# Performance work log

Measured on AMD Instinct MI355X. Metric: run time of the kernel, lower is better.

## Reference

```python
"""Two-layer hybrid streaming encoder trunk, one inference step serving two request groups that share all weights.

Each layer:
  x += W_out( concat[ RG-LRU group (512), short gated conv group (256), chunked spatial-gating MLP group (256) ] )
       where all groups read slices of ONE combined input projection of RMSNorm(x)
  x += CrossAttn_4heads( RMSNorm(x), memory K/V )
  x += ConvFFN( RMSNorm(x) )   (gated MLP, causal depthwise conv width 3 on the gate branch)
Final RMSNorm.

Inputs:
  x_prompt (BATCH, SEQ, D_MODEL), x_sample (DEC_BATCH, DEC_SEQ, D_MODEL), mem_prompt (BATCH, 256, D_MODEL)
  cache_mem_k, cache_mem_v (DEPTH, DEC_BATCH, 256, 4, 256)
  state_conv_a (DEPTH, DEC_BATCH, 3, 512)     last 3 pre-conv rows of the RG-LRU branch
  state_h_a    (DEPTH, DEC_BATCH, 512)        RG-LRU hidden state
  state_conv_b (DEPTH, DEC_BATCH, 2, 256)     last 2 rows of C*(W_in x) of the short-conv mixer
  state_conv_ffn (DEPTH, DEC_BATCH, 2, D_FF)  last 2 up-projected gate rows of the ConvFFN
  followed by the weights.
Output tuple:
  (y_prompt (BATCH, SEQ, D_MODEL), y_sample (DEC_BATCH, DEC_SEQ, D_MODEL),
   new_conv_a_prompt (DEPTH, BATCH, 3, 512), new_h_a_prompt (DEPTH, BATCH, 512),
   new_conv_b_prompt (DEPTH, BATCH, 2, 256), new_conv_ffn_prompt (DEPTH, BATCH, 2, D_FF),
   new_mem_k_prompt, new_mem_v_prompt (DEPTH, BATCH, 256, 4, 256),
   new_conv_a_sample (DEPTH, DEC_BATCH, 3, 512), new_h_a_sample (DEPTH, DEC_BATCH, 512),
   new_conv_b_sample (DEPTH, DEC_BATCH, 2, 256), new_conv_ffn_sample (DEPTH, DEC_BATCH, 2, D_FF),
   new_v_chunk_sample (DEPTH, DEC_BATCH, DEC_SEQ, 256))
"""
import jax, jax.numpy as jnp
from jax import lax

D_MODEL = 1024
BATCH = 8
SEQ = 4096
DEPTH = 2
DEC_BATCH = 8
DEC_SEQ = 32

D_MIX = D_MODEL
A_WIDTH = D_MIX // 2
A_HEADS = 8
A_HD = A_WIDTH // A_HEADS
A_CONV = 4
RG_C = 8.0
B_WIDTH = D_MIX // 4
B_CONV = 3
C_WIDTH = D_MIX // 4
C_HEADS = 4
C_HD = C_WIDTH // C_HEADS
MLP_CHUNK = 128
N_MEM = 256
X_HEADS = 4
X_HD = D_MODEL // X_HEADS
D_FF = ((8 * D_MODEL // 3 + 127) // 128) * 128
FFN_CONV = 3
EPS = 1e-6
IN_COLS = 2 * A_WIDTH + 3 * B_WIDTH + 2 * C_WIDTH
SPLITS = (A_WIDTH, 2 * A_WIDTH, 2 * A_WIDTH + B_WIDTH, 2 * A_WIDTH + 2 * B_WIDTH,
          2 * A_WIDTH + 3 * B_WIDTH, 2 * A_WIDTH + 3 * B_WIDTH + C_WIDTH)


def rms_norm(x, g):
    x32 = x.astype(jnp.float32)
    y = x32 * lax.rsqrt(jnp.mean(x32 * x32, axis=-1, keepdims=True) + EPS)
    return (y * g.astype(jnp.float32)).astype(x.dtype)


def group_rms_norm(x, g):
    bsz, t, _ = x.shape
    xg = x.reshape(bsz, t, C_HEADS, C_HD).astype(jnp.float32)
    y = xg * lax.rsqrt(jnp.mean(xg * xg, axis=-1, keepdims=True) + EPS)
    return (y.reshape(bsz, t, C_WIDTH) * g.astype(jnp.float32)).astype(x.dtype)


def causal_dwconv(x, prev, w):
    width = w.shape[0]
    t = x.shape[1]
    xp = jnp.concatenate([prev.astype(x.dtype), x], axis=1)
    y = xp[:, 0:t] * w[0]
    for k in range(1, width):
        y = y + xp[:, k:k + t] * w[k]
    return y, xp[:, t:]


def rg_lru(x, h0, w_r, b_r, w_i, b_i, lam):
    bsz, t, _ = x.shape
    f32 = jnp.float32
    x32 = x.astype(f32)
    xh = x32.reshape(bsz, t, A_HEADS, A_HD)
    r = jax.nn.sigmoid(jnp.einsum('bthi,hij->bthj', xh, w_r.astype(f32)).reshape(bsz, t, A_WIDTH) + b_r.astype(f32))
    gi = jax.nn.sigmoid(jnp.einsum('bthi,hij->bthj', xh, w_i.astype(f32)).reshape(bsz, t, A_WIDTH) + b_i.astype(f32))
    log_a = -RG_C * r * jax.nn.softplus(-lam.astype(f32))
    a = jnp.exp(log_a)
    b = jnp.sqrt(-jnp.expm1(2.0 * log_a)) * (gi * x32)
    b = b.at[:, 0].add(a[:, 0] * h0.astype(f32))

    def combine(left, right):
        a_l, b_l = left
        a_r, b_rr = right
        return a_l * a_r, a_r * b_l + b_rr

    _, h = lax.associative_scan(combine, (a, b), axis=1)
    return h.astype(x.dtype), h[:, -1].astype(x.dtype)


def chunk_spatial_gate(u, v, w_s, b_s):
    bsz, t, _ = v.shape
    L = min(t, MLP_CHUNK)
    n = t // L
    mask = jnp.tril(jnp.ones((L, L), dtype=bool))
    w = jnp.where(mask, w_s[:, :L, :L], 0)
    vc = v.reshape(bsz, n, L, C_HEADS, C_HD)
    bias = jnp.transpose(b_s[:, :L])[None, None, :, :, None]
    mixed = jnp.einsum('hts,bnshc->bnthc', w, vc) + bias
    return u * mixed.reshape(bsz, t, C_WIDTH)


def memory_kv(mem, w_k, w_v):
    bsz, m, _ = mem.shape
    k = (mem @ w_k).reshape(bsz, m, X_HEADS, X_HD)
    v = (mem @ w_v).reshape(bsz, m, X_HEADS, X_HD)
    return k, v


def cross_attend(xn, k, v, w_q, w_o):
    bsz, t, _ = xn.shape
    f32 = jnp.float32
    q = (xn @ w_q).reshape(bsz, t, X_HEADS, X_HD)
    s = jnp.einsum('bthd,bmhd->bhtm', q.astype(f32), k.astype(f32)) * (X_HD ** -0.5)
    p = jax.nn.softmax(s, axis=-1)
    o = jnp.einsum('bhtm,bmhd->bthd', p, v.astype(f32)).astype(xn.dtype)
    return o.reshape(bsz, t, D_MODEL) @ w_o


def trunk_layer(x, mem_k, mem_v, conv_a_prev, h_prev, conv_b_prev, ffn_prev, lp):
    xn = rms_norm(x, lp['g_mix'])
    z = xn @ lp['w_in']
    xa, ga, xb, gb, gc, uc, vc = jnp.split(z, SPLITS, axis=-1)
    xa, conv_a_new = causal_dwconv(xa, conv_a_prev, lp['conv_a_w'])
    xa = xa + lp['conv_a_b']
    ha, h_new = rg_lru(xa, h_prev, lp['w_rg'], lp['b_rg'], lp['w_ig'], lp['b_ig'], lp['lam'])
    y_a = jax.nn.gelu(ga) * ha
    zb, conv_b_new = causal_dwconv(gc * xb, conv_b_prev, lp['conv_b_w'])
    y_b = gb * zb
    uc = jax.nn.gelu(uc)
    vc = group_rms_norm(jax.nn.gelu(vc), lp['g_v'])
    y_c = chunk_spatial_gate(uc, vc, lp['w_s'], lp['b_s'])
    x = x + jnp.concatenate([y_a, y_b, y_c], axis=-1) @ lp['w_out']
    x = x + cross_attend(rms_norm(x, lp['g_x']), mem_k, mem_v, lp['w_q'], lp['w_o'])
    gu = rms_norm(x, lp['g_ffn']) @ lp['w_up']
    g, u = jnp.split(gu, 2, axis=-1)
    g, ffn_new = causal_dwconv(g, ffn_prev, lp['conv_f_w'])
    x = x + (jax.nn.silu(g) * u) @ lp['w_down']
    return x, conv_a_new, h_new, conv_b_new, ffn_new, vc


def setup_inputs(seed: int = 0) -> dict:
    key = jax.random.key(seed)
    ks = iter(jax.random.split(key, 40))

    def nrm(shape, scale):
        return jax.random.normal(next(ks), shape, jnp.float32) * scale

    def gain(shape):
        return 1.0 + nrm(shape, 0.05)

    u = jax.random.uniform(next(ks), (DEPTH, A_WIDTH), jnp.float32, minval=0.9, maxval=0.999)
    a_base = u ** (1.0 / RG_C)
    lam = jnp.log(a_base) - jnp.log1p(-a_base)
    return {
        "x_prompt": nrm((BATCH, SEQ, D_MODEL), 1.0),
        "x_sample": nrm((DEC_BATCH, DEC_SEQ, D_MODEL), 1.0),
        "mem_prompt": nrm((BATCH, N_MEM, D_MODEL), 1.0),
        "cache_mem_k": nrm((DEPTH, DEC_BATCH, N_MEM, X_HEADS, X_HD), 1.0),
        "cache_mem_v": nrm((DEPTH, DEC_BATCH, N_MEM, X_HEADS, X_HD), 1.0),
        "state_conv_a": nrm((DEPTH, DEC_BATCH, A_CONV - 1, A_WIDTH), 1.0),
        "state_h_a": nrm((DEPTH, DEC_BATCH, A_WIDTH), 0.5),
        "state_conv_b": nrm((DEPTH, DEC_BATCH, B_CONV - 1, B_WIDTH), 1.0),
        "state_conv_ffn": nrm((DEPTH, DEC_BATCH, FFN_CONV - 1, D_FF), 1.0),
        "g_mix": gain((DEPTH, D_MODEL)),
        "w_in": nrm((DEPTH, D_MODEL, IN_COLS), D_MODEL ** -0.5),
        "conv_a_w": nrm((DEPTH, A_CONV, A_WIDTH), A_CONV ** -0.5),
        "conv_a_b": nrm((DEPTH, A_WIDTH), 0.02),
        "w_rg": nrm((DEPTH, A_HEADS, A_HD, A_HD), A_HD ** -0.5),
        "b_rg": nrm((DEPTH, A_WIDTH), 0.02),
        "w_ig": nrm((DEPTH, A_HEADS, A_HD, A_HD), A_HD ** -0.5),
        "b_ig": nrm((DEPTH, A_WIDTH), 0.02),
        "lam": lam,
        "conv_b_w": nrm((DEPTH, B_CONV, B_WIDTH), B_CONV ** -0.5),
        "g_v": gain((DEPTH, C_WIDTH)),
        "w_s": nrm((DEPTH, C_HEADS, MLP_CHUNK, MLP_CHUNK), 0.5 * MLP_CHUNK ** -0.5),
        "b_s": 1.0 + nrm((DEPTH, C_HEADS, MLP_CHUNK), 0.1),
        "w_out": nrm((DEPTH, D_MIX, D_MODEL), D_MIX ** -0.5),
        "g_x": gain((DEPTH, D_MODEL)),
        "w_q": nrm((DEPTH, D_MODEL, D_MODEL), D_MODEL ** -0.5),
        "w_k": nrm((DEPTH, D_MODEL, D_MODEL), D_MODEL ** -0.5),
        "w_v": nrm((DEPTH, D_MODEL, D_MODEL), D_MODEL ** -0.5),
        "w_o": nrm((DEPTH, D_MODEL, D_MODEL), D_MODEL ** -0.5),
        "g_ffn": gain((DEPTH, D_MODEL)),
        "w_up": nrm((DEPTH, D_MODEL, 2 * D_FF), D_MODEL ** -0.5),
        "conv_f_w": nrm((DEPTH, FFN_CONV, D_FF), FFN_CONV ** -0.5),
        "w_down": nrm((DEPTH, D_FF, D_MODEL), D_FF ** -0.5),
        "g_final": gain((D_MODEL,)),
    }


def reference(x_prompt, x_sample, mem_prompt, cache_mem_k, cache_mem_v, state_conv_a, state_h_a,
              state_conv_b, state_conv_ffn, g_mix, w_in, conv_a_w, conv_a_b, w_rg, b_rg, w_ig, b_ig,
              lam, conv_b_w, g_v, w_s, b_s, w_out, g_x, w_q, w_k, w_v, w_o, g_ffn, w_up, conv_f_w,
              w_down, g_final):
    bp = x_prompt.shape[0]
    xp, xs = x_prompt, x_sample
    p_ca, p_h, p_cb, p_cf, p_mk, p_mv = [], [], [], [], [], []
    s_ca, s_h, s_cb, s_cf, s_vc = [], [], [], [], []
    for l in range(DEPTH):
        lp = dict(g_mix=g_mix[l], w_in=w_in[l], conv_a_w=conv_a_w[l], conv_a_b=conv_a_b[l],
                  w_rg=w_rg[l], b_rg=b_rg[l], w_ig=w_ig[l], b_ig=b_ig[l], lam=lam[l],
                  conv_b_w=conv_b_w[l], g_v=g_v[l], w_s=w_s[l], b_s=b_s[l], w_out=w_out[l],
                  g_x=g_x[l], w_q=w_q[l], w_o=w_o[l], g_ffn=g_ffn[l], w_up=w_up[l],
                  conv_f_w=conv_f_w[l], w_down=w_down[l])
        mk, mv = memory_kv(mem_prompt, w_k[l], w_v[l])
        dt = xp.dtype
        xp, ca, hh, cb, cf, _ = trunk_layer(
            xp, mk, mv,
            jnp.zeros((bp, A_CONV - 1, A_WIDTH), dt), jnp.zeros((bp, A_WIDTH), dt),
            jnp.zeros((bp, B_CONV - 1, B_WIDTH), dt), jnp.zeros((bp, FFN_CONV - 1, D_FF), dt), lp)
        p_ca.append(ca); p_h.append(hh); p_cb.append(cb); p_cf.append(cf); p_mk.append(mk); p_mv.append(mv)
        xs, ca2, hh2, cb2, cf2, vc2 = trunk_layer(
            xs, cache_mem_k[l], cache_mem_v[l], state_conv_a[l], state_h_a[l],
            state_conv_b[l], state_conv_ffn[l], lp)
        s_ca.append(ca2); s_h.append(hh2); s_cb.append(cb2); s_cf.append(cf2); s_vc.append(vc2)
    y_prompt = rms_norm(xp, g_final)
    y_sample = rms_norm(xs, g_final)
    return (y_prompt, y_sample,
            jnp.stack(p_ca), jnp.stack(p_h), jnp.stack(p_cb), jnp.stack(p_cf), jnp.stack(p_mk), jnp.stack(p_mv),
            jnp.stack(s_ca), jnp.stack(s_h), jnp.stack(s_cb), jnp.stack(s_cf), jnp.stack(s_vc))
```

## Files before the change

### kernel.hip

```cpp
#include <hip/hip_runtime.h>
#include <hip/hip_cooperative_groups.h>
#include <cstdio>
#include <cstdint>
namespace cg = cooperative_groups;
#ifndef PROBE
#define PROBE 0
#endif

#define LAS __attribute__((address_space(3)))
typedef unsigned short bf16_t;
typedef short bf16x8 __attribute__((ext_vector_type(8)));
typedef float f32x4 __attribute__((ext_vector_type(4)));
typedef float f32x2 __attribute__((ext_vector_type(2)));
typedef unsigned u32x4 __attribute__((ext_vector_type(4)));
typedef unsigned u32x2 __attribute__((ext_vector_type(2)));

constexpr int D = 1024, BP = 8, SEQ = 4096, BS = 8, TS = 32, DEPTH = 2;
constexpr int MP = BP * SEQ, MS = BS * TS, MT = MP + MS;
constexpr int INC = 2304, DFF = 2816, NMEM = 256, AW = 512, BW = 256, CW = 256;
constexpr int Z_XA = 0, Z_GA = 512, Z_XB = 1024, Z_GB = 1280, Z_GC = 1536, Z_UC = 1792, Z_VC = 2048;
constexpr float EPS = 1e-6f;
constexpr int NWAVES = 8, NTHREADS = 512;

constexpr size_t O_YP = 0, O_YS = O_YP + (size_t)MP * D, O_CAP = O_YS + (size_t)MS * D, O_HAP = O_CAP + DEPTH * BP * 3 * AW,
                 O_CBP = O_HAP + DEPTH * BP * AW, O_CFP = O_CBP + DEPTH * BP * 2 * BW, O_MKP = O_CFP + DEPTH * BP * 2 * DFF,
                 O_MVP = O_MKP + (size_t)DEPTH * BP * NMEM * D, O_CAS = O_MVP + (size_t)DEPTH * BP * NMEM * D, O_HAS = O_CAS + DEPTH * BS * 3 * AW,
                 O_CBS = O_HAS + DEPTH * BS * AW, O_CFS = O_CBS + DEPTH * BS * 2 * BW, O_VCS = O_CFS + DEPTH * BS * 2 * DFF,
                 O_END = O_VCS + DEPTH * BS * TS * CW;

constexpr size_t MiB = 1u << 20;
constexpr size_t WS_WIN = 0, WS_WOUT = 5 * MiB, WS_WQ = 7 * MiB, WS_WK = 9 * MiB, WS_WV = 11 * MiB, WS_WO = 13 * MiB, WS_WUP = 15 * MiB, WS_WDN = 26 * MiB;
constexpr size_t WS_MEMB = 32 * MiB, WS_KBP = 36 * MiB, WS_VTP = 40 * MiB, WS_KBS = 44 * MiB, WS_VTS = 48 * MiB, WS_WST = 52 * MiB, WS_GT = WS_WST + 131072, WS_AGG = 53 * MiB, WS_SS = 54 * MiB + 256 * 1024, WS_BAR = 55 * MiB + 512 * 1024;
constexpr size_t WS_XN = 56 * MiB, WS_BIG = 121 * MiB;
constexpr size_t B_Z = WS_BIG, B_HLOC = WS_BIG + 146 * MiB, B_PCUM = WS_BIG + 211 * MiB, B_Y = WS_BIG + 276 * MiB;
constexpr size_t B_Q = WS_BIG, B_P = WS_BIG + 65 * MiB, B_O = WS_BIG + 130 * MiB, B_PS = WS_BIG + 195 * MiB;
constexpr size_t B_GU = WS_BIG;
constexpr size_t B_GUS = WS_BIG + 200 * MiB;
constexpr size_t B_SBG = WS_BIG + 204 * MiB, B_SBU = WS_BIG + 207 * MiB, B_SBL = WS_BIG + 210 * MiB;
constexpr size_t WS_END = WS_BIG + (size_t)MT * 2 * DFF * 2;
constexpr size_t WS_SSP = 476 * MiB;
static_assert(WS_END <= WS_SSP && WS_SSP + (size_t)7 * MT * 64 <= 512 * MiB, "workspace");
static_assert(WS_XN + (size_t)MT * D * 2 <= WS_BIG, "xn");

constexpr int LDS_RING = 131072, LDS_EX = LDS_RING, LDS_MISC = LDS_EX + 8192, LDS_BYTES = 147456;

enum { I_XP = 0, I_XS, I_MEM, I_CK, I_CV, I_SCA, I_SHA, I_SCB, I_SCF, I_GMIX, I_WIN, I_CAW, I_CAB, I_WRG, I_BRG, I_WIG, I_BIG, I_LAM, I_CBW, I_GV, I_WS, I_BSS,
       I_WOUT, I_GX, I_WQ, I_WK, I_WV, I_WO, I_GFFN, I_WUP, I_CFW, I_WDN, I_GFIN, N_IN };

struct Args { const float* in[N_IN]; float* out; unsigned char* ws; };

__device__ __forceinline__ unsigned f2bf(float f) { unsigned u = __builtin_bit_cast(unsigned, f); return (u + 0x7fffu + ((u >> 16) & 1u)) >> 16; }
__device__ __forceinline__ unsigned pk2(float lo, float hi) { return f2bf(lo) | (f2bf(hi) << 16); }
__device__ __forceinline__ float bf2f(unsigned v) { return __builtin_bit_cast(float, v << 16); }
__device__ __forceinline__ float bflo(unsigned w) { return __builtin_bit_cast(float, w << 16); }
__device__ __forceinline__ float bfhi(unsigned w) { return __builtin_bit_cast(float, w & 0xffff0000u); }
__device__ __forceinline__ unsigned cvt_pk_bf16(float lo, float hi) { unsigned r; asm volatile("v_cvt_pk_bf16_f32 %0, %1, %2" : "=v"(r) : "v"(lo), "v"(hi)); return r; }
__device__ __forceinline__ float fexp(float x) { return __builtin_amdgcn_exp2f(x * 1.4426950408889634f); }
__device__ __forceinline__ float sigm(float x) { return __builtin_amdgcn_rcpf(1.0f + fexp(-x)); }
__device__ __forceinline__ float gelu_t(float x) { const float u = 0.7978845608028654f * (x + 0.044715f * x * x * x); return x * sigm(2.0f * u); }
__device__ __forceinline__ float silu(float x) { return x * sigm(x); }
__device__ __forceinline__ float shx(float v, int m, int lane) { return __builtin_bit_cast(float, __builtin_amdgcn_ds_bpermute((lane ^ m) << 2, __builtin_bit_cast(int, v))); }
__device__ __forceinline__ float wave_sum(float v, int lane) {
#pragma unroll
    for (int o = 1; o < 64; o <<= 1) v += shx(v, o, lane);
    return v;
}
#define LDS_WAIT() asm volatile("s_waitcnt lgkmcnt(0)" ::: "memory")
__device__ __forceinline__ float ss_rstd(f32x4 p) { return 1.0f / sqrtf(((p[0] + p[1]) + (p[2] + p[3])) * (1.f / 1024.f) + 1e-6f); }
__device__ __forceinline__ int opaque_tid(int wave_s) { int l; asm volatile("v_mbcnt_lo_u32_b32 %0, -1, 0\n\tv_mbcnt_hi_u32_b32 %0, -1, %0" : "=v"(l)); return wave_s * 64 + l; }

namespace pg8 {
constexpr int BM = 256, BK = 64, HALF = 128, HTB = HALF * BK * 2, NXCD = 8, WGM = 8;
__device__ __forceinline__ int lds_byte(int r, int c) { const int st = (r >> 4) * 2 + (c >> 5), rr = r & 15, cc = c & 31, ob = rr * 64 + cc * 2; return st * 1024 + (ob ^ (((ob >> 9) & 1) << 5)); }
__device__ __forceinline__ void stage_rc(int b, int& R, int& C) { const int st = b / 1024, sb = b % 1024, swz = sb ^ (((sb >> 9) & 1) << 5); R = (st >> 1) * 16 + swz / 64; C = (st & 1) * 32 + (swz % 64) / 2; }
__device__ __forceinline__ int perm32(int rho) { const int n = rho >> 4, i = rho & 15; return 8 * (i >> 2) + 4 * n + (i & 3); }
// ... 289 lines not shown
            PG8_WAIT_V(8); PG8_WAIT_L(0); PG8_BAR; PG8_MMA(1, 0, At, B0); PG8_MMA(1, 1, At, B1); PG8_BAR; PG8_SCHED;
        }
        if constexpr (ALIGN_EPI) { if (wr == 0) PG8_BAR; }
        E(acc, cur, wr, wc, fr, fq, lds);
        if (!has_next) break;
#pragma unroll
        for (int a = 0; a < 2; ++a)
#pragma unroll
            for (int b = 0; b < 2; ++b)
#pragma unroll
                for (int m = 0; m < 4; ++m)
#pragma unroll
                    for (int n = 0; n < 2; ++n) acc[a][b][m][n] = (f32x4){0.f, 0.f, 0.f, 0.f};
        cur = nxt; cA = nA; cB = nB; ++ui;
        if constexpr (ALIGN_EPI) { if (wr == 1) PG8_BAR; }
    }
    PG8_WAIT_V(0);
    if constexpr (!ALIGN_EPI) { if (wr == 0) PG8_BAR; }
    PG8_BAR;
#undef PG8_SA
#undef PG8_SB
#undef PG8_STAGE
#undef PG8_LDA
#undef PG8_LDB
#undef PG8_MMA
#undef PG8_WAIT_V
#undef PG8_WAIT_L
#undef PG8_BAR
#undef PG8_SCHED
}
}

struct KVSched {
    int c, G; const char* ws;
    __device__ __forceinline__ bool next(int i, pg8::Unit& u) const {
        const int L = i * G + c; if (c < 0 || L >= 96) return false;
        const int kind = L >> 5, r = L & 31;
        if (kind < 2) { u.pm = kind * 16 + (r >> 2); u.pn = r & 3; } else { u.pm = 32 + (r >> 3); u.pn = r & 7; }
        return true;
    }
    __device__ __forceinline__ size_t offA(const pg8::Unit& u) const { const int kind = u.pm >> 4, pm = u.pm & 15; int k2 = (kind == 2); asm volatile("" : "+v"(k2));
        return (size_t)ws + WS_MEMB + (size_t)k2 * (WS_WV - WS_MEMB) + (size_t)pm * 256 * 1024 * 2; }
    __device__ __forceinline__ size_t offB(const pg8::Unit& u) const { const int kind = u.pm >> 4; int k1 = (kind == 1), k2 = (kind == 2); asm volatile("" : "+v"(k1), "+v"(k2));
        return (size_t)ws + WS_WK + (size_t)k1 * (WS_WV - WS_WK) + (size_t)k2 * (WS_MEMB - WS_WK) + (size_t)u.pn * 256 * 1024 * 2; }
};


#define XB_TMO      128
#define XB_XCNT(j)  (256  + 64 * (j))
#define XB_XSUB(j)  (1280 + 64 * (j))
#define XB_XGEN(j)  (2304 + 64 * (j))
#define XB_TOP      3328
#define XB_TOPGEN   3392
#define XCD_BAR_WORDS 3456
#define XB_SPIN_CAP (1u << 22)
__device__ __forceinline__ unsigned xb_ld(unsigned* p)              { return __hip_atomic_load(p, __ATOMIC_RELAXED, __HIP_MEMORY_SCOPE_AGENT); }
__device__ __forceinline__ unsigned xb_add(unsigned* p, unsigned v) { return __hip_atomic_fetch_add(p, v, __ATOMIC_RELAXED, __HIP_MEMORY_SCOPE_AGENT); }
__device__ __forceinline__ unsigned xb_xcc_id() { return (unsigned)__builtin_amdgcn_s_getreg((3 << 11) | 20) & 0xFu; }
#define XB_SPIN(cond, bar) do { unsigned _sp = 0; while (cond) { __builtin_amdgcn_s_sleep(1); \
    if ((++_sp & 255u) == 0u) { if (xb_ld(&(bar)[XB_TMO])) break; if (_sp > XB_SPIN_CAP) { atomicAdd(&(bar)[XB_TMO], 1u); break; } } } } while (0)
struct XcdBarrier { unsigned* bar; unsigned x; volatile LAS unsigned* st; };
__device__ __forceinline__ void xcd_barrier_complete(unsigned* bar, unsigned x, unsigned& nloc, unsigned& nx) {
    const unsigned G = gridDim.x * gridDim.y * gridDim.z;
    unsigned sum, cnt, mine, sp = 0u;
    for (;;) {
        sum = 0u; cnt = 0u; mine = 0u;
#pragma unroll
        for (unsigned j = 0; j < 16; ++j) { const unsigned c = xb_ld(&bar[XB_XCNT(j)]); sum += c; cnt += (c > 0u) ? 1u : 0u; mine = (j == x) ? c : mine; }
        if (sum == G) break;
        __builtin_amdgcn_s_sleep(1);
        if ((++sp & 255u) == 0u) { if (xb_ld(&bar[XB_TMO])) break; if (sp > XB_SPIN_CAP) { atomicAdd(&bar[XB_TMO], 1u); break; } }
    }
    nloc = mine > 0u ? mine : 1u; nx = cnt > 0u ? cnt : 1u;
}
__device__ __forceinline__ void xcd_barrier(const XcdBarrier& b) {
    asm volatile("s_waitcnt vmcnt(0)" ::: "memory");
    __syncthreads();
// ... 35 lines not shown
    }
    LDS_WAIT();
    const int c = lane & 7;
#pragma unroll
    for (int j = 0; j < 4; ++j) { const int n = (lane >> 3) + 8 * j; const LAS float* s = scr + (8 * c) * 33 + n;
        u32x4 o; o.x = pk2(s[0 * 33], s[1 * 33]); o.y = pk2(s[2 * 33], s[3 * 33]); o.z = pk2(s[4 * 33], s[5 * 33]); o.w = pk2(s[6 * 33], s[7 * 33]);
        int drow = n0 + n; if (gu) { const int up = drow >= gu, f = up ? drow - gu : drow; drow = ((f >> 7) << 8) + (up << 7) + (f & 127); }
        *(u32x4*)(WT + (size_t)drow * K + k0 + 8 * c) = o; }
    LDS_WAIT();
}

__device__ __forceinline__ void first_rows(const float* Xp, const float* Xs, bf16_t* XNo, float* ss, int gw, int NGW, int lane) {
    for (int m0 = gw; m0 < MT; m0 += 2 * NGW) {
        const int m1 = m0 + NGW; const bool two = m1 < MT; const int mb = two ? m1 : m0;
        const f32x4* xa = (const f32x4*)(m0 < MP ? Xp + (size_t)m0 * D : Xs + (size_t)(m0 - MP) * D) + lane;
        const f32x4* xb = (const f32x4*)(mb < MP ? Xp + (size_t)mb * D : Xs + (size_t)(mb - MP) * D) + lane;
        f32x4 va[4], vb[4]; float sa = 0.f, sb = 0.f;
#pragma unroll
        for (int j = 0; j < 4; ++j) { va[j] = xa[64 * j]; vb[j] = xb[64 * j]; }
#pragma unroll
        for (int j = 0; j < 4; ++j) { sa += (va[j].x * va[j].x + va[j].y * va[j].y) + (va[j].z * va[j].z + va[j].w * va[j].w); sb += (vb[j].x * vb[j].x + vb[j].y * vb[j].y) + (vb[j].z * vb[j].z + vb[j].w * vb[j].w); }
        sa = wave_sum(sa, lane); sb = wave_sum(sb, lane);
        if (lane < 4) { ss[(size_t)m0 * 4 + lane] = lane == 0 ? sa : 0.f; if (two) ss[(size_t)m1 * 4 + lane] = lane == 0 ? sb : 0.f; }
        u32x2* oa = (u32x2*)(XNo + (size_t)m0 * D) + lane; u32x2* ob = (u32x2*)(XNo + (size_t)mb * D) + lane;
#pragma unroll
        for (int j = 0; j < 4; ++j) { u32x2 w; w.x = pk2(va[j].x, va[j].y); w.y = pk2(va[j].z, va[j].w); oa[64 * j] = w; if (two) { w.x = pk2(vb[j].x, vb[j].y); w.y = pk2(vb[j].z, vb[j].w); ob[64 * j] = w; } }
    }
}

typedef __attribute__((address_space(4))) const unsigned char* kptr_t;
typedef const float* cfp_t; typedef float* fp_t; typedef unsigned char* ucp_t;
#define INP(k) (*(const __attribute__((address_space(4))) cfp_t*)(kp + 8 * (k)))
#define X out
#define WIN_T ((bf16_t*)(ws + WS_WIN))
#define WOUT_T ((bf16_t*)(ws + WS_WOUT))
#define WQ_T ((bf16_t*)(ws + WS_WQ))
#define WK_T ((bf16_t*)(ws + WS_WK))
#define WV_T ((bf16_t*)(ws + WS_WV))
#define WO_T ((bf16_t*)(ws + WS_WO))
#define WUP_T ((bf16_t*)(ws + WS_WUP))
#define WDN_T ((bf16_t*)(ws + WS_WDN))
#define MEMB ((bf16_t*)(ws + WS_MEMB))
#define KBP ((bf16_t*)(ws + WS_KBP))
#define VTP ((bf16_t*)(ws + WS_VTP))
#define KBS ((bf16_t*)(ws + WS_KBS))
#define VTS ((bf16_t*)(ws + WS_VTS))
#define WST ((bf16_t*)(ws + WS_WST))
#define AGG ((float*)(ws + WS_AGG))
#define SSQ(i) ((float*)(ws + WS_SSP) + (size_t)(i) * MT * 4)
#define GT_R ((bf16_t*)(ws + WS_GT))
#define GT_I ((bf16_t*)(ws + WS_GT + 65536))
#define XN ((bf16_t*)(ws + WS_XN))
#define gZ ((bf16_t*)(ws + B_Z))
#define HLOC ((float*)(ws + B_HLOC))
#define PCUM ((float*)(ws + B_PCUM))
#define gY ((bf16_t*)(ws + B_Y))
#define gQ ((bf16_t*)(ws + B_Q))
#define gP ((bf16_t*)(ws + B_P))
#define gO ((bf16_t*)(ws + B_O))
#define PS ((bf16_t*)(ws + B_PS))
#define GU ((bf16_t*)(ws + B_GU))
#define GUS ((bf16_t*)(ws + B_GUS))
#define SBG ((float*)(ws + B_SBG))
#define SBU ((float*)(ws + B_SBU))
#define SBL ((float*)(ws + B_SBL))
__global__ void __launch_bounds__(NTHREADS, 2) trunk_fwd(Args args) {
    extern __shared__ __attribute__((aligned(16))) unsigned char lds_raw[];
    LAS unsigned char* lds = (LAS unsigned char*)lds_raw;
    cg::grid_group grid = cg::this_grid();
    const int wave_s = __builtin_amdgcn_readfirstlane(threadIdx.x >> 6);
#define LANE_STATE() int G = gridDim.x, bid = blockIdx.x; asm volatile("" : "+s"(G), "+s"(bid)); const int NGW = G * NWAVES, NGT = G * NTHREADS; (void)NGW; (void)NGT; \
    const int tid = opaque_tid(wave_s), lane = tid & 63, wave = wave_s; const int gw = bid * NWAVES + wave; const int gt = bid * NTHREADS + tid; (void)lane; (void)gw; (void)gt; \
    kptr_t kp = (kptr_t)__builtin_amdgcn_kernarg_segment_ptr(); asm volatile("" : "+s"(kp)); \
    float* const out = *(const __attribute__((address_space(4))) fp_t*)(kp + 8 * N_IN); unsigned char* const ws = *(const __attribute__((address_space(4))) ucp_t*)(kp + 8 * N_IN + 8); (void)out; (void)ws
    {
        LANE_STATE();
        if (bid == 0) for (int i = tid; i < XCD_BAR_WORDS; i += NTHREADS) __hip_atomic_store((unsigned*)(ws + WS_BAR) + i, 0u, __ATOMIC_RELAXED, __HIP_MEMORY_SCOPE_AGENT);
        if (tid < 32) ((LAS unsigned*)(lds + LDS_MISC))[tid] = 0u;
        __threadfence();
        grid.sync();
        if (tid == 0) (void)xb_add((unsigned*)(ws + WS_BAR) + XB_XCNT(xb_xcc_id()), 1u);
    }
#define GRID_SYNC() do { kptr_t kp_ = (kptr_t)__builtin_amdgcn_kernarg_segment_ptr(); asm volatile("" : "+s"(kp_)); \
        XcdBarrier b_; b_.bar = (unsigned*)(*(const __attribute__((address_space(4))) ucp_t*)(kp_ + 8 * N_IN + 8) + WS_BAR); b_.x = xb_xcc_id(); b_.st = (volatile LAS unsigned*)(lds + LDS_MISC); \
        xcd_barrier(b_); if (PROBE == 3) xcd_barrier(b_); } while (0)

    for (int l = 0; l < DEPTH; ++l) {
        for (int dup0 = 0; dup0 < ((PROBE == 1 || PROBE == 5) ? 2 : 1); ++dup0) {
        {
            LANE_STATE();
            LAS float* scr = (LAS float*)(lds + wave * 16384);
            const float* w_in = INP(I_WIN) + (size_t)l * D * INC; const float* w_out = INP(I_WOUT) + (size_t)l * D * D; const float* w_q = INP(I_WQ) + (size_t)l * D * D;
            const float* w_k = INP(I_WK) + (size_t)l * D * D; const float* w_v = INP(I_WV) + (size_t)l * D * D; const float* w_o = INP(I_WO) + (size_t)l * D * D;
            const float* w_up = INP(I_WUP) + (size_t)l * D * 2 * DFF; const float* w_dn = INP(I_WDN) + (size_t)l * DFF * D; const float* c_v = INP(I_CV) + (size_t)l * BS * NMEM * D;
            constexpr int T_IN = 16 * (INC / 32), T_SQ = 16 * 32, T_UP = 16 * (2 * DFF / 32), T_DN = (DFF / 64) * 32, T_CV = 32 * 32;
            constexpr int T_G = 16;
            constexpr int NIT = T_IN + 5 * T_SQ + T_UP + T_DN + T_CV + 2 * T_G;
            for (int it = gw; it < NIT; it += NGW) {
                int r = it;
                if (r < T_IN) { transpose_item(w_in, D, INC, WIN_T, scr, r, lane, INP(I_GMIX) + l * D); continue; } r -= T_IN;
                if (r < T_SQ) { transpose_item(w_out, D, D, WOUT_T, scr, r, lane); continue; } r -= T_SQ;
                if (r < T_SQ) { transpose_item(w_q, D, D, WQ_T, scr, r, lane, INP(I_GX) + l * D); continue; } r -= T_SQ;
                if (r < T_SQ) { transpose_item(w_k, D, D, WK_T, scr, r, lane); continue; } r -= T_SQ;
                if (r < T_SQ) { transpose_item(w_v, D, D, WV_T, scr, r, lane); continue; } r -= T_SQ;
                if (r < T_SQ) { transpose_item(w_o, D, D, WO_T, scr, r, lane); continue; } r -= T_SQ;
                if (r < T_UP) { transpose_item(w_up, D, 2 * DFF, WUP_T, scr, r, lane, INP(I_GFFN) + l * D, DFF); continue; } r -= T_UP;
                if (r < T_DN) { transpose_item(w_dn, DFF, D, WDN_T, scr, r, lane); continue; } r -= T_DN;
                if (r < T_CV) { transpose_item(c_v, BS * NMEM, D, VTS, scr, r, lane); continue; } r -= T_CV;
                if (r < T_G) { transpose_item(INP(I_WRG) + ((size_t)l * 8 + (r >> 1)) * 4096, 64, 64, GT_R + (r >> 1) * 4096, scr, r & 1, lane); continue; } r -= T_G;
                transpose_item(INP(I_WIG) + ((size_t)l * 8 + (r >> 1)) * 4096, 64, 64, GT_I + (r >> 1) * 4096, scr, r & 1, lane);
            }
            {
                const f32x4* ck = (const f32x4*)(INP(I_CK) + (size_t)l * BS * NMEM * D); u32x2* dk = (u32x2*)KBS;
                for (int i = gt; i < BS * NMEM * D / 4; i += NGT) { const f32x4 v = ck[i]; u32x2 w; w.x = pk2(v.x, v.y); w.y = pk2(v.z, v.w); dk[i] = w; }
                if (l == 0) { const f32x4* mm = (const f32x4*)INP(I_MEM); u32x2* dm = (u32x2*)MEMB;
                    for (int i = gt; i < BP * NMEM * D / 4; i += NGT) { const f32x4 v = mm[i]; u32x2 w; w.x = pk2(v.x, v.y); w.y = pk2(v.z, v.w); dm[i] = w; } }
                const float* wsl = INP(I_WS) + (size_t)l * 4 * 128 * 128;
                for (int i = gt; i < 4 * 128 * 128; i += NGT) { const int s = i & 127, t = (i >> 7) & 127; WST[i] = (bf16_t)f2bf(s <= t ? wsl[i] : 0.f); }
            }
            if (l == 0) first_rows(INP(I_XP), INP(I_XS), XN, SSQ(0), gw, NGW, lane);
        }
        GRID_SYNC();
        }
        {
            LANE_STATE();
            KVSched S; S.G = G; S.c = bid >= 160 ? bid - 160 : -1; S.ws = (const char*)ws;
            pg8::Gemm g{(const bf16_t*)nullptr, (const bf16_t*)nullptr, D, D, D};
            pg8::EpiKV E{out + O_MKP + (size_t)l * BP * NMEM * D, out + O_MVP + (size_t)l * BP * NMEM * D, KBP, VTP};
            pg8::gemm_phase<pg8::EpiKV, KVSched, true>(lds, g, S, E, wave_s);
        }
#define GEMM_BF16(s_) do { const int s = (s_); pg8::GSched S; pg8::Gemm g; pg8::EpiBf16 E; E.scale = 1.f; E.ss = nullptr; E.smp = 0; \
        if (s == 0) { S.init(MT / 256, INC / 256, G, bid); S.aPm = (size_t)256 * D * 2; S.bPn = (size_t)256 * D * 2; g = pg8::Gemm{XN, WIN_T, D, D, D}; E.O = gZ; E.ldc = INC; E.ss = SSQ(3 * l); } \
        else if (s == 1) { S.init(MT / 256, D / 256, G, bid); S.aPm = (size_t)256 * D * 2; S.bPn = (size_t)256 * D * 2; g = pg8::Gemm{XN, WQ_T, D, D, D}; E.O = gQ; E.ldc = D; E.scale = 0.0625f; E.ss = SSQ(3 * l + 1); } \
        else if (s == 2) { S.init(MP / 256, 4, G, bid); S.aPm = (size_t)256 * D * 2; S.aPn = 512; S.bPn = (size_t)256 * 2048 * 2; S.bPm = 512; S.bShift = 4; g = pg8::Gemm{gP, VTP, D, 2048, 256}; E.O = gO; E.ldc = D; } \
        else { S.init(1, 32, G, (bid + G - 64) % G); S.mode = 2; g = pg8::Gemm{PS, VTS, 8192, 2048, 256}; E.O = gO + (size_t)MP * D; E.ldc = D; E.smp = 1; } \
        pg8::gemm_phase<pg8::EpiBf16, pg8::GSched, true>(lds, g, S, E, wave_s); } while (0)
#define GEMM_RES(s_) do { const int s = (s_); pg8::GSched S; S.init(MT / 256, D / 256, G, bid); pg8::Gemm g; \
        if (s == 0) { g = pg8::Gemm{gY, WOUT_T, D, D, D}; S.aPm = (size_t)256 * D * 2; } \
        else if (s == 1) { g = pg8::Gemm{gO, WO_T, D, D, D}; S.aPm = (size_t)256 * D * 2; } \
        else { g = pg8::Gemm{GU, WDN_T, DFF, DFF, DFF}; S.aPm = (size_t)256 * DFF * 2; } \
        S.bPn = (size_t)256 * g.ldb * 2; \
        pg8::EpiResid E{XN, SSQ(3 * l + 1 + s)}; \
        pg8::gemm_phase<pg8::EpiResid, pg8::GSched, true>(lds, g, S, E, wave_s); } while (0)

        for (int rep = 0; rep < 13; ++rep) { if (rep == 4 || rep == 9 || rep == 11) continue;
          const int ndup = ((PROBE == 1 && (rep == 1 || rep == 2)) || (PROBE == 4 && rep == 1) || (PROBE == 6 && rep == 2)) ? 2 : ((PROBE == 2 && (rep == 0 || rep == 5 || rep == 6 || rep == 7 || rep == 10)) ? 2 : 1);
          for (int dup = 0; dup < ndup; ++dup) {
            if (rep == 0 || rep == 5 || rep == 7) {
                LANE_STATE();
                const int s0 = rep == 0 ? 0 : (rep == 5 ? 1 : 2), ns = rep == 7 ? 2 : 1;
                for (int q = 0; q < ns; ++q) GEMM_BF16(s0 + q);
            } else if (rep == 10) {
                LANE_STATE();
                pg8::GSched S; S.init(MT / 256, 2 * DFF / 256, G, bid); S.aPm = (size_t)256 * D * 2; S.bPn = (size_t)256 * D * 2;
                const pg8::Gemm g{XN, WUP_T, D, D, D};
                const pg8::EpiAct E{GU, INP(I_SCF) + (size_t)l * BS * 2 * DFF, out + O_CFS + (size_t)l * BS * 2 * DFF, SBG, SBU, SBL, INP(I_CFW) + (size_t)l * 3 * DFF, SSQ(3 * l + 2)};
                pg8::gemm_phase<pg8::EpiAct, pg8::GSched, true>(lds, g, S, E, wave_s);
            } else if (rep == 1) {
                LANE_STATE();
                {
                    LAS bf16_t* vT = (LAS bf16_t*)lds;
                    constexpr int VP = 136;
                    const float* gvp = INP(I_GV) + l * CW; const float* bsp = INP(I_BSS) + l * 4 * 128;
                    for (int un = (bid + G / 2) % G; un < 8 + 256; un += G) {
                        int rowbase, nrows, sb = -1;
                        if (un < 8) { sb = un; rowbase = MP + un * TS; nrows = TS; } else { rowbase = (un - 8) * 128; nrows = 128; }
                        {
                            const int rl = tid >> 5, cgp = tid & 31;
                            f32x4 g0 = *(const f32x4*)(gvp + cgp * 8), g1 = *(const f32x4*)(gvp + cgp * 8 + 4);
                            for (int p = 0; p < nrows / 16; ++p) {
                                const int r = p * 16 + rl;
                                const u32x4 raw = *(const u32x4*)(gZ + (size_t)(rowbase + r) * INC + Z_VC + cgp * 8);
                                float v[8] = {bflo(raw.x), bfhi(raw.x), bflo(raw.y), bfhi(raw.y), bflo(raw.z), bfhi(raw.z), bflo(raw.w), bfhi(raw.w)};
                                float ss = 0.f;
#pragma unroll
                                for (int k = 0; k < 8; ++k) { v[k] = gelu_t(v[k]); ss += v[k] * v[k]; }
                                ss += shx(ss, 1, lane); ss += shx(ss, 2, lane); ss += shx(ss, 4, lane);
                                const float rstd = 1.0f / sqrtf(ss * (1.f / 64.f) + EPS);
                                const float gg[8] = {g0.x, g0.y, g0.z, g0.w, g1.x, g1.y, g1.z, g1.w};
#pragma unroll
                                for (int k = 0; k < 8; ++k) { v[k] = v[k] * rstd * gg[k]; vT[(cgp * 8 + k) * VP + r] = (bf16_t)f2bf(v[k]); }
                                if (sb >= 0) { float* vo = out + O_VCS + ((size_t)(l * BS + sb) * TS + r) * CW + cgp * 8;
                                    *(f32x4*)vo = (f32x4){v[0], v[1], v[2], v[3]}; *(f32x4*)(vo + 4) = (f32x4){v[4], v[5], v[6], v[7]}; }
                            }
// ... 161 lines not shown
                        __syncthreads();
                    }
                }
            } else if (rep == 3 || rep == 8 || rep == 12) {
                LANE_STATE();
                if (rep == 12) {
                    const float* cfw = INP(I_CFW) + (size_t)l * 3 * DFF;
                    pg8::GSched S0; S0.init(MT / 256, D / 256, G, bid); pg8::Unit u0;
                    for (int i = 0; S0.next(i, u0); ++i) {
                        const int pm = u0.pm; if (pm >= 128 || tid >= DFF / 8) continue;
                        const int c0 = tid * 8, b = pm >> 4;
                        float w0[8], w1[8], w2[8], p2[8], p1[8], g0[8], g1[8], u0_[8], u1_[8];
#pragma unroll
                        for (int k = 0; k < 8; ++k) { w0[k] = cfw[c0 + k]; w1[k] = cfw[DFF + c0 + k]; w2[k] = cfw[2 * DFF + c0 + k]; p2[k] = 0.f; p1[k] = 0.f; }
                        if ((pm & 15) != 0) {
#pragma unroll
                            for (int k = 0; k < 8; ++k) { p2[k] = SBL[((size_t)(pm - 1) * 2 + 0) * DFF + c0 + k]; p1[k] = SBL[((size_t)(pm - 1) * 2 + 1) * DFF + c0 + k]; } }
#pragma unroll
                        for (int k = 0; k < 8; ++k) { g0[k] = SBG[((size_t)pm * 2 + 0) * DFF + c0 + k]; g1[k] = SBG[((size_t)pm * 2 + 1) * DFF + c0 + k]; u0_[k] = SBU[((size_t)pm * 2 + 0) * DFF + c0 + k]; u1_[k] = SBU[((size_t)pm * 2 + 1) * DFF + c0 + k]; }
                        float ha[8], hb[8];
#pragma unroll
                        for (int k = 0; k < 8; ++k) { ha[k] = silu(w0[k] * p2[k] + w1[k] * p1[k] + w2[k] * g0[k]) * u0_[k]; hb[k] = silu(w0[k] * p1[k] + w1[k] * g0[k] + w2[k] * g1[k]) * u1_[k]; }
                        u32x4 w; w.x = pk2(ha[0], ha[1]); w.y = pk2(ha[2], ha[3]); w.z = pk2(ha[4], ha[5]); w.w = pk2(ha[6], ha[7]);
                        *(u32x4*)(GU + (size_t)(pm * 256) * DFF + c0) = w;
                        w.x = pk2(hb[0], hb[1]); w.y = pk2(hb[2], hb[3]); w.z = pk2(hb[4], hb[5]); w.w = pk2(hb[6], hb[7]);
                        *(u32x4*)(GU + (size_t)(pm * 256 + 1) * DFF + c0) = w;
                        if ((pm & 15) == 15 && u0.pn == 0) { float* o = out + O_CFP + ((size_t)(l * 8 + b) * 2) * DFF + c0;
#pragma unroll
                            for (int k = 0; k < 8; ++k) { o[k] = SBL[((size_t)pm * 2 + 0) * DFF + c0 + k]; o[DFF + k] = SBL[((size_t)pm * 2 + 1) * DFF + c0 + k]; } }
                    }
                    asm volatile("s_waitcnt vmcnt(0)" ::: "memory"); __syncthreads();
                }
                GEMM_RES(rep == 3 ? 0 : (rep == 8 ? 1 : 2));
            } else if (rep == 6) {
                LANE_STATE();
                for (int sub = 0; sub < 2; ++sub) {
                    pg8::GSched S; pg8::Gemm g; pg8::EpiSoftmax E;
                    if (sub == 0) { S.init(MP / 256, 4, G, bid); S.aPm = (size_t)256 * D * 2; S.aPn = 512; S.bPn = 512; S.bPm = (size_t)256 * D * 2; S.bShift = 4; g = pg8::Gemm{gQ, KBP, D, D, 256}; E.O = gP; E.ldc = D; E.smp = 0; }
                    else { S.init(1, 32, G, (bid + G - 64) % G); S.mode = 1; g = pg8::Gemm{gQ + (size_t)MP * D, KBS, D, D, 256}; E.O = PS; E.ldc = 8192; E.smp = 1; }
                    pg8::gemm_phase<pg8::EpiSoftmax, pg8::GSched, true>(lds, g, S, E, wave_s);
                }
            }
            GRID_SYNC();
          }
        }
    }
    {
        LANE_STATE();
        const float* gain = INP(I_GFIN);
        f32x4 gv[4];
#pragma unroll
        for (int j = 0; j < 4; ++j) gv[j] = ((const f32x4*)gain)[lane + 64 * j];
        for (int m0 = gw; m0 < MT; m0 += 2 * NGW) {
            const int m1 = m0 + NGW; const bool two = m1 < MT; const int mb = two ? m1 : m0;
            const u32x2* xa = (const u32x2*)(XN + (size_t)m0 * D) + lane; const u32x2* xb = (const u32x2*)(XN + (size_t)mb * D) + lane;
            u32x2 pa[4], pb[4];
#pragma unroll
            for (int j = 0; j < 4; ++j) { pa[j] = xa[64 * j]; pb[j] = xb[64 * j]; }
            const float ra = ss_rstd(*(const f32x4*)(SSQ(6) + (size_t)m0 * 4)), rb = ss_rstd(*(const f32x4*)(SSQ(6) + (size_t)mb * 4));
            f32x4* ya = (f32x4*)(out + (size_t)m0 * D) + lane; f32x4* yb = (f32x4*)(out + (size_t)mb * D) + lane;
#pragma unroll
            for (int j = 0; j < 4; ++j) { ya[64 * j] = (f32x4){bflo(pa[j].x), bfhi(pa[j].x), bflo(pa[j].y), bfhi(pa[j].y)} * ra * gv[j]; if (two) yb[64 * j] = (f32x4){bflo(pb[j].x), bfhi(pb[j].x), bflo(pb[j].y), bfhi(pb[j].y)} * rb * gv[j]; }
        }
    }
}

// ... 21 lines not shown
```

Baseline: 2.828 ms.

## Double-buffer layer weights and overlap next-layer conversion with current-layer phases

Moves the per-layer weight transpose/bf16 conversion into a helper and gives layer 1 its own workspace buffers, selected by wsel/ksel offsets. Only layer 0 still converts up front. Layer 1's conversion is split into three parts that blocks with bid >= 4 run after certain GEMM phases of layer 0. This removes a dedicated conversion phase and its grid sync at the start of layer 1. In exchange it uses more workspace memory and adds work, and memory-bandwidth contention, to those layer-0 phases.

```diff
diff --git a/kernel.hip b/kernel.hip
--- a/kernel.hip
+++ b/kernel.hip
@@ -41,6 +41,8 @@
 constexpr size_t WS_SSP = 476 * MiB;
 static_assert(WS_END <= WS_SSP && WS_SSP + (size_t)7 * MT * 64 <= 512 * MiB, "workspace");
 static_assert(WS_XN + (size_t)MT * D * 2 <= WS_BIG, "xn");
+constexpr size_t WSEL1 = 480 * MiB, KSEL1 = 418 * MiB;
+static_assert(WS_WDN + (size_t)D * DFF * 2 + WSEL1 <= 512 * MiB && WS_KBS + KSEL1 >= WS_BIG + 341 * MiB && WS_GT + 131072 + KSEL1 <= WS_SSP, "second buffer set");
 
 constexpr int LDS_RING = 131072, LDS_EX = LDS_RING, LDS_MISC = LDS_EX + 8192, LDS_BYTES = 147456;
 
@@ -396,7 +398,7 @@
 }
 
 struct KVSched {
-    int c, G; const char* ws;
+    int c, G; const char* ws; size_t wsel;
     __device__ __forceinline__ bool next(int i, pg8::Unit& u) const {
         const int L = i * G + c; if (c < 0 || L >= 96) return false;
         const int kind = L >> 5, r = L & 31;
@@ -404,9 +406,9 @@
         return true;
     }
     __device__ __forceinline__ size_t offA(const pg8::Unit& u) const { const int kind = u.pm >> 4, pm = u.pm & 15; int k2 = (kind == 2); asm volatile("" : "+v"(k2));
-        return (size_t)ws + WS_MEMB + (size_t)k2 * (WS_WV - WS_MEMB) + (size_t)pm * 256 * 1024 * 2; }
+        return (size_t)ws + WS_MEMB + (size_t)k2 * (WS_WV + wsel - WS_MEMB) + (size_t)pm * 256 * 1024 * 2; }
     __device__ __forceinline__ size_t offB(const pg8::Unit& u) const { const int kind = u.pm >> 4; int k1 = (kind == 1), k2 = (kind == 2); asm volatile("" : "+v"(k1), "+v"(k2));
-        return (size_t)ws + WS_WK + (size_t)k1 * (WS_WV - WS_WK) + (size_t)k2 * (WS_MEMB - WS_WK) + (size_t)u.pn * 256 * 1024 * 2; }
+        return (size_t)ws + WS_WK + wsel + (size_t)k1 * (WS_WV - WS_WK) + (size_t)k2 * (WS_MEMB - WS_WK - wsel) + (size_t)u.pn * 256 * 1024 * 2; }
 };
 
 
@@ -508,24 +510,24 @@
 typedef const float* cfp_t; typedef float* fp_t; typedef unsigned char* ucp_t;
 #define INP(k) (*(const __attribute__((address_space(4))) cfp_t*)(kp + 8 * (k)))
 #define X out
-#define WIN_T ((bf16_t*)(ws + WS_WIN))
-#define WOUT_T ((bf16_t*)(ws + WS_WOUT))
-#define WQ_T ((bf16_t*)(ws + WS_WQ))
-#define WK_T ((bf16_t*)(ws + WS_WK))
-#define WV_T ((bf16_t*)(ws + WS_WV))
-#define WO_T ((bf16_t*)(ws + WS_WO))
-#define WUP_T ((bf16_t*)(ws + WS_WUP))
-#define WDN_T ((bf16_t*)(ws + WS_WDN))
+#define WIN_T ((bf16_t*)(ws + WS_WIN + wsel))
+#define WOUT_T ((bf16_t*)(ws + WS_WOUT + wsel))
+#define WQ_T ((bf16_t*)(ws + WS_WQ + wsel))
+#define WK_T ((bf16_t*)(ws + WS_WK + wsel))
+#define WV_T ((bf16_t*)(ws + WS_WV + wsel))
+#define WO_T ((bf16_t*)(ws + WS_WO + wsel))
+#define WUP_T ((bf16_t*)(ws + WS_WUP + wsel))
+#define WDN_T ((bf16_t*)(ws + WS_WDN + wsel))
 #define MEMB ((bf16_t*)(ws + WS_MEMB))
 #define KBP ((bf16_t*)(ws + WS_KBP))
 #define VTP ((bf16_t*)(ws + WS_VTP))
-#define KBS ((bf16_t*)(ws + WS_KBS))
-#define VTS ((bf16_t*)(ws + WS_VTS))
-#define WST ((bf16_t*)(ws + WS_WST))
+#define KBS ((bf16_t*)(ws + WS_KBS + ksel))
+#define VTS ((bf16_t*)(ws + WS_VTS + ksel))
+#define WST ((bf16_t*)(ws + WS_WST + ksel))
 #define AGG ((float*)(ws + WS_AGG))
 #define SSQ(i) ((float*)(ws + WS_SSP) + (size_t)(i) * MT * 4)
-#define GT_R ((bf16_t*)(ws + WS_GT))
-#define GT_I ((bf16_t*)(ws + WS_GT + 65536))
+#define GT_R ((bf16_t*)(ws + WS_GT + ksel))
+#define GT_I ((bf16_t*)(ws + WS_GT + 65536 + ksel))
 #define XN ((bf16_t*)(ws + WS_XN))
 #define gZ ((bf16_t*)(ws + B_Z))
 #define HLOC ((float*)(ws + B_HLOC))
@@ -540,6 +542,39 @@
 #define SBG ((float*)(ws + B_SBG))
 #define SBU ((float*)(ws + B_SBU))
 #define SBL ((float*)(ws + B_SBL))
+__device__ __forceinline__ void convert_layer(kptr_t kp, unsigned char* ws, LAS unsigned char* lds, const int l, const int part, const int nparts, const int gw, const int NGW, const int gt, const int NGT, const int lane, const int wave) {
+            const size_t wsel = (size_t)(l & 1) * WSEL1, ksel = (size_t)(l & 1) * KSEL1;
+            LAS float* scr = (LAS float*)(lds + wave * 16384);
+            const float* w_in = INP(I_WIN) + (size_t)l * D * INC; const float* w_out = INP(I_WOUT) + (size_t)l * D * D; const float* w_q = INP(I_WQ) + (size_t)l * D * D;
+            const float* w_k = INP(I_WK) + (size_t)l * D * D; const float* w_v = INP(I_WV) + (size_t)l * D * D; const float* w_o = INP(I_WO) + (size_t)l * D * D;
+            const float* w_up = INP(I_WUP) + (size_t)l * D * 2 * DFF; const float* w_dn = INP(I_WDN) + (size_t)l * DFF * D; const float* c_v = INP(I_CV) + (size_t)l * BS * NMEM * D;
+            constexpr int T_IN = 16 * (INC / 32), T_SQ = 16 * 32, T_UP = 16 * (2 * DFF / 32), T_DN = (DFF / 64) * 32, T_CV = 32 * 32;
+            constexpr int T_G = 16;
+            constexpr int NIT = T_IN + 5 * T_SQ + T_UP + T_DN + T_CV + 2 * T_G;
+            for (int it = (NIT * part) / nparts + gw; it < (NIT * (part + 1)) / nparts; it += NGW) {
+                int r = it;
+                if (r < T_IN) { transpose_item(w_in, D, INC, WIN_T, scr, r, lane, INP(I_GMIX) + l * D); continue; } r -= T_IN;
+                if (r < T_SQ) { transpose_item(w_out, D, D, WOUT_T, scr, r, lane); continue; } r -= T_SQ;
+                if (r < T_SQ) { transpose_item(w_q, D, D, WQ_T, scr, r, lane, INP(I_GX) + l * D); continue; } r -= T_SQ;
+                if (r < T_SQ) { transpose_item(w_k, D, D, WK_T, scr, r, lane); continue; } r -= T_SQ;
+                if (r < T_SQ) { transpose_item(w_v, D, D, WV_T, scr, r, lane); continue; } r -= T_SQ;
+                if (r < T_SQ) { transpose_item(w_o, D, D, WO_T, scr, r, lane); continue; } r -= T_SQ;
+                if (r < T_UP) { transpose_item(w_up, D, 2 * DFF, WUP_T, scr, r, lane, INP(I_GFFN) + l * D, DFF); continue; } r -= T_UP;
+                if (r < T_DN) { transpose_item(w_dn, DFF, D, WDN_T, scr, r, lane); continue; } r -= T_DN;
+                if (r < T_CV) { transpose_item(c_v, BS * NMEM, D, VTS, scr, r, lane); continue; } r -= T_CV;
+                if (r < T_G) { transpose_item(INP(I_WRG) + ((size_t)l * 8 + (r >> 1)) * 4096, 64, 64, GT_R + (r >> 1) * 4096, scr, r & 1, lane); continue; } r -= T_G;
+                transpose_item(INP(I_WIG) + ((size_t)l * 8 + (r >> 1)) * 4096, 64, 64, GT_I + (r >> 1) * 4096, scr, r & 1, lane);
+            }
+            if (part == 0) {
+                const f32x4* ck = (const f32x4*)(INP(I_CK) + (size_t)l * BS * NMEM * D); u32x2* dk = (u32x2*)KBS;
+                for (int i = gt; i < BS * NMEM * D / 4; i += NGT) { const f32x4 v = ck[i]; u32x2 w; w.x = pk2(v.x, v.y); w.y = pk2(v.z, v.w); dk[i] = w; }
+                if (l == 0) { const f32x4* mm = (const f32x4*)INP(I_MEM); u32x2* dm = (u32x2*)MEMB;
+                    for (int i = gt; i < BP * NMEM * D / 4; i += NGT) { const f32x4 v = mm[i]; u32x2 w; w.x = pk2(v.x, v.y); w.y = pk2(v.z, v.w); dm[i] = w; } }
+                const float* wsl = INP(I_WS) + (size_t)l * 4 * 128 * 128;
+                for (int i = gt; i < 4 * 128 * 128; i += NGT) { const int s = i & 127, t = (i >> 7) & 127; WST[i] = (bf16_t)f2bf(s <= t ? wsl[i] : 0.f); }
+            }
+}
+
 __global__ void __launch_bounds__(NTHREADS, 2) trunk_fwd(Args args) {
     extern __shared__ __attribute__((aligned(16))) unsigned char lds_raw[];
     LAS unsigned char* lds = (LAS unsigned char*)lds_raw;
@@ -562,45 +597,19 @@
         xcd_barrier(b_); if (PROBE == 3) xcd_barrier(b_); } while (0)
 
     for (int l = 0; l < DEPTH; ++l) {
+        const size_t wsel = (size_t)(l & 1) * WSEL1, ksel = (size_t)(l & 1) * KSEL1;
+        if (l == 0)
         for (int dup0 = 0; dup0 < ((PROBE == 1 || PROBE == 5) ? 2 : 1); ++dup0) {
         {
             LANE_STATE();
-            LAS float* scr = (LAS float*)(lds + wave * 16384);
-            const float* w_in = INP(I_WIN) + (size_t)l * D * INC; const float* w_out = INP(I_WOUT) + (size_t)l * D * D; const float* w_q = INP(I_WQ) + (size_t)l * D * D;
-            const float* w_k = INP(I_WK) + (size_t)l * D * D; const float* w_v = INP(I_WV) + (size_t)l * D * D; const float* w_o = INP(I_WO) + (size_t)l * D * D;
-            const float* w_up = INP(I_WUP) + (size_t)l * D * 2 * DFF; const float* w_dn = INP(I_WDN) + (size_t)l * DFF * D; const float* c_v = INP(I_CV) + (size_t)l * BS * NMEM * D;
-            constexpr int T_IN = 16 * (INC / 32), T_SQ = 16 * 32, T_UP = 16 * (2 * DFF / 32), T_DN = (DFF / 64) * 32, T_CV = 32 * 32;
-            constexpr int T_G = 16;
-            constexpr int NIT = T_IN + 5 * T_SQ + T_UP + T_DN + T_CV + 2 * T_G;
-            for (int it = gw; it < NIT; it += NGW) {
-                int r = it;
-                if (r < T_IN) { transpose_item(w_in, D, INC, WIN_T, scr, r, lane, INP(I_GMIX) + l * D); continue; } r -= T_IN;
-                if (r < T_SQ) { transpose_item(w_out, D, D, WOUT_T, scr, r, lane); continue; } r -= T_SQ;
-                if (r < T_SQ) { transpose_item(w_q, D, D, WQ_T, scr, r, lane, INP(I_GX) + l * D); continue; } r -= T_SQ;
-                if (r < T_SQ) { transpose_item(w_k, D, D, WK_T, scr, r, lane); continue; } r -= T_SQ;
-                if (r < T_SQ) { transpose_item(w_v, D, D, WV_T, scr, r, lane); continue; } r -= T_SQ;
-                if (r < T_SQ) { transpose_item(w_o, D, D, WO_T, scr, r, lane); continue; } r -= T_SQ;
-                if (r < T_UP) { transpose_item(w_up, D, 2 * DFF, WUP_T, scr, r, lane, INP(I_GFFN) + l * D, DFF); continue; } r -= T_UP;
-                if (r < T_DN) { transpose_item(w_dn, DFF, D, WDN_T, scr, r, lane); continue; } r -= T_DN;
-                if (r < T_CV) { transpose_item(c_v, BS * NMEM, D, VTS, scr, r, lane); continue; } r -= T_CV;
-                if (r < T_G) { transpose_item(INP(I_WRG) + ((size_t)l * 8 + (r >> 1)) * 4096, 64, 64, GT_R + (r >> 1) * 4096, scr, r & 1, lane); continue; } r -= T_G;
-                transpose_item(INP(I_WIG) + ((size_t)l * 8 + (r >> 1)) * 4096, 64, 64, GT_I + (r >> 1) * 4096, scr, r & 1, lane);
-            }
-            {
-                const f32x4* ck = (const f32x4*)(INP(I_CK) + (size_t)l * BS * NMEM * D); u32x2* dk = (u32x2*)KBS;
-                for (int i = gt; i < BS * NMEM * D / 4; i += NGT) { const f32x4 v = ck[i]; u32x2 w; w.x = pk2(v.x, v.y); w.y = pk2(v.z, v.w); dk[i] = w; }
-                if (l == 0) { const f32x4* mm = (const f32x4*)INP(I_MEM); u32x2* dm = (u32x2*)MEMB;
-                    for (int i = gt; i < BP * NMEM * D / 4; i += NGT) { const f32x4 v = mm[i]; u32x2 w; w.x = pk2(v.x, v.y); w.y = pk2(v.z, v.w); dm[i] = w; } }
-                const float* wsl = INP(I_WS) + (size_t)l * 4 * 128 * 128;
-                for (int i = gt; i < 4 * 128 * 128; i += NGT) { const int s = i & 127, t = (i >> 7) & 127; WST[i] = (bf16_t)f2bf(s <= t ? wsl[i] : 0.f); }
-            }
+            convert_layer(kp, ws, lds, l, 0, 1, gw, NGW, gt, NGT, lane, wave);
             if (l == 0) first_rows(INP(I_XP), INP(I_XS), XN, SSQ(0), gw, NGW, lane);
         }
         GRID_SYNC();
         }
         {
             LANE_STATE();
-            KVSched S; S.G = G; S.c = bid >= 160 ? bid - 160 : -1; S.ws = (const char*)ws;
+            KVSched S; S.G = G; S.c = bid >= 160 ? bid - 160 : -1; S.ws = (const char*)ws; S.wsel = wsel;
             pg8::Gemm g{(const bf16_t*)nullptr, (const bf16_t*)nullptr, D, D, D};
             pg8::EpiKV E{out + O_MKP + (size_t)l * BP * NMEM * D, out + O_MVP + (size_t)l * BP * NMEM * D, KBP, VTP};
             pg8::gemm_phase<pg8::EpiKV, KVSched, true>(lds, g, S, E, wave_s);
@@ -626,6 +635,7 @@
                 LANE_STATE();
                 const int s0 = rep == 0 ? 0 : (rep == 5 ? 1 : 2), ns = rep == 7 ? 2 : 1;
                 for (int q = 0; q < ns; ++q) GEMM_BF16(s0 + q);
+                if (rep == 5 && l + 1 < DEPTH) { LANE_STATE(); if (bid >= 4) convert_layer(kp, ws, lds, l + 1, 1, 3, gw - 4 * NWAVES, NGW - 4 * NWAVES, gt - 4 * NTHREADS, NGT - 4 * NTHREADS, lane, wave); }
             } else if (rep == 10) {
                 LANE_STATE();
                 pg8::GSched S; S.init(MT / 256, 2 * DFF / 256, G, bid); S.aPm = (size_t)256 * D * 2; S.bPn = (size_t)256 * D * 2;
@@ -853,6 +863,7 @@
                     asm volatile("s_waitcnt vmcnt(0)" ::: "memory"); __syncthreads();
                 }
                 GEMM_RES(rep == 3 ? 0 : (rep == 8 ? 1 : 2));
+                if (rep != 12 && l + 1 < DEPTH) { LANE_STATE(); if (bid >= 4) convert_layer(kp, ws, lds, l + 1, rep == 3 ? 0 : 2, 3, gw - 4 * NWAVES, NGW - 4 * NWAVES, gt - 4 * NTHREADS, NGT - 4 * NTHREADS, lane, wave); }
             } else if (rep == 6) {
                 LANE_STATE();
                 for (int sub = 0; sub < 2; ++sub) {
```

Result: no change. 2.802 ms (-0.9%).
